# Kernel tuning notes

Measured on AMD Instinct MI355X. Metric: run time of the kernel, lower is better.

The kernel has to match this reference:

```python
"""Two layers of a hybrid decoder trunk with three parallel causal token mixers.

Each layer: h = RMSNorm(x); one combined input projection of h is split into
  A) multi-scale retention (RetNet, chunkwise-recurrent form, rotary q/k, per-head GroupNorm),
  B) forgetting attention (FoX: softmax attention with cumulative log-forget-gate bias), swept in 128-query blocks,
  C) multi-scale causal pooling (PoolFormer: trailing means over 2/4/8/16 positions minus identity,
     per-group linear map, per-channel scale),
each branch multiplied by its own SiLU gate path, projected to D_MODEL, merged with per-channel
sigmoid gates computed from h (one gate per branch), then one output projection and a residual add.
A final RMSNorm follows the last layer.

Inputs: x (BATCH, SEQ, D_MODEL) float32 plus per-layer stacked parameters.
Output: (BATCH, SEQ, D_MODEL).
"""
import jax, jax.numpy as jnp
from jax import lax
import numpy as np

D_MODEL = 2048
BATCH = 8
SEQ = 2048
DEPTH = 2

HEAD_DIM = 128
RET_WIDTH = D_MODEL // 2
N_RET_HEADS = RET_WIDTH // HEAD_DIM
FOX_WIDTH = D_MODEL // 2
N_FOX_HEADS = FOX_WIDTH // HEAD_DIM
POOL_WIDTH = D_MODEL // 2
POOL_WINDOWS = (2, 4, 8, 16)
N_POOL_GROUPS = len(POOL_WINDOWS)
POOL_GROUP_DIM = POOL_WIDTH // N_POOL_GROUPS
N_BRANCH = 3
RET_CHUNK = 128
Q_BLOCK = 128
ROPE_THETA = 10000.0
EPS = 1e-6
NEG_INF = -1e30
C_IN = 4 * RET_WIDTH + 4 * FOX_WIDTH + N_FOX_HEADS + 2 * POOL_WIDTH + N_BRANCH * D_MODEL


def rms_norm(x, g):
    xf = x.astype(jnp.float32)
    y = xf * lax.rsqrt(jnp.mean(xf * xf, axis=-1, keepdims=True) + EPS)
    return (y * g.astype(jnp.float32)).astype(x.dtype)


def rotary(t, pos):
    half = t.shape[-1] // 2
    inv = ROPE_THETA ** (-jnp.arange(half, dtype=jnp.float32) / half)
    ang = pos.astype(jnp.float32)[:, None] * inv[None, :]
    cos = jnp.cos(ang)[None, :, None, :]
    sin = jnp.sin(ang)[None, :, None, :]
    t1, t2 = t[..., :half], t[..., half:]
    return jnp.concatenate([t1 * cos - t2 * sin, t1 * sin + t2 * cos], axis=-1)


def retention(q, k, v):
    '''Chunkwise-recurrent multi-scale retention. q,k: (B,S,H,dk), v: (B,S,H,dv), float32.'''
    bsz, s, h, dk = q.shape
    dv = v.shape[-1]
    n = s // RET_CHUNK
    pos = jnp.arange(s)
    q = rotary(q, pos)
    k = rotary(k, pos) * (dk ** -0.5)
    log_g = jnp.log1p(-jnp.exp2(-5.0 - jnp.arange(h, dtype=jnp.float32)))
    idx = jnp.arange(RET_CHUNK, dtype=jnp.float32)
    diff = idx[:, None] - idx[None, :]
    decay = jnp.where(diff >= 0, jnp.exp(log_g[:, None, None] * jnp.maximum(diff, 0.0)), 0.0)
    xi = jnp.exp(log_g[:, None] * (idx + 1.0))[None, :, :, None]
    zeta = jnp.exp(log_g[:, None] * (RET_CHUNK - 1.0 - idx))[None, :, :, None]
    g_chunk = jnp.exp(log_g * RET_CHUNK)[None, :, None, None]

    def chunks(t):
        return t.reshape(bsz, n, RET_CHUNK, h, t.shape[-1]).transpose(1, 0, 3, 2, 4)

    def step(state, qkv):
        qc, kc, vc = qkv
        inner = jnp.einsum('bhqd,bhkd->bhqk', qc, kc) * decay
        out = (jnp.einsum('bhqk,bhkv->bhqv', inner, vc)
               + jnp.einsum('bhqd,bhdv->bhqv', qc, state) * xi)
        state = g_chunk * state + jnp.einsum('bhkd,bhkv->bhdv', kc * zeta, vc)
        return state, out

    state0 = jnp.zeros((bsz, h, dk, dv), jnp.float32)
    _, outs = lax.scan(step, state0, (chunks(q), chunks(k), chunks(v)))
    return outs.transpose(1, 0, 3, 2, 4).reshape(bsz, s, h, dv)


def head_group_norm(y, g):
    mu = jnp.mean(y, axis=-1, keepdims=True)
    var = jnp.mean(jnp.square(y - mu), axis=-1, keepdims=True)
    yn = (y - mu) * lax.rsqrt(var + EPS)
    return yn * g.astype(jnp.float32).reshape(y.shape[-2], y.shape[-1])


def forgetting_attention(q, k, v, f_logit):
    '''FoX attention. q,k,v: (B,S,H,d) float32; f_logit: (B,S,H). Causal, 128-query blocks.'''
    bsz, s, h, d = q.shape
    n = s // Q_BLOCK
    scale = d ** -0.5
    c = jnp.cumsum(jax.nn.log_sigmoid(f_logit), axis=1).transpose(0, 2, 1)
    qh = q.transpose(0, 2, 1, 3)
    kh = k.transpose(0, 2, 1, 3)
    vh = v.transpose(0, 2, 1, 3)
    qb = qh.reshape(bsz, h, n, Q_BLOCK, d).transpose(2, 0, 1, 3, 4)
    cb = c.reshape(bsz, h, n, Q_BLOCK).transpose(2, 0, 1, 3)
    qpos = jnp.arange(s).reshape(n, Q_BLOCK)
    kpos = jnp.arange(s)

    def block(args):
        qi, ci, pi = args
        logits = (jnp.einsum('bhqd,bhkd->bhqk', qi, kh) * scale
                  + ci[..., None] - c[:, :, None, :])
        logits = jnp.where(pi[:, None] >= kpos[None, :], logits, NEG_INF)
        p = jax.nn.softmax(logits, axis=-1)
        return jnp.einsum('bhqk,bhkd->bhqd', p, vh)

    out = lax.map(block, (qb, cb, qpos))
    return out.transpose(1, 0, 3, 2, 4).reshape(bsz, s, h, d)


def pool_mixer(u, w_pool, pool_scale):
    '''Causal multi-scale pooling. u: (B,S,P) float32; w_pool: (G,Dg,Dg); pool_scale: (P,).'''
    bsz, s, p = u.shape
    cs = jnp.cumsum(u, axis=1)
    t = jnp.arange(s, dtype=jnp.float32) + 1.0
    groups = []
    for gi, w in enumerate(POOL_WINDOWS):
        sl = slice(gi * POOL_GROUP_DIM, (gi + 1) * POOL_GROUP_DIM)
        csg = cs[..., sl]
        prev = jnp.pad(csg, ((0, 0), (w, 0), (0, 0)))[:, :s]
        mean = (csg - prev) / jnp.minimum(t, float(w))[None, :, None]
        groups.append(mean - u[..., sl])
    pooled = jnp.stack(groups, axis=2)
    mixed = jnp.einsum('bsgc,gcd->bsgd', pooled, w_pool.astype(jnp.float32)).reshape(bsz, s, p)
    return mixed * pool_scale.astype(jnp.float32)


def hybrid_layer(x, norm_g, w_in, ret_gn_g, fox_b_f, pool_w, pool_scale,
                 w_ret_branch, w_fox_branch, w_pool_branch, w_out):
    bsz, s, _ = x.shape
    h = rms_norm(x, norm_g)
    proj = jnp.matmul(h, w_in).astype(jnp.float32)
    sizes = [RET_WIDTH] * 4 + [FOX_WIDTH] * 4 + [N_FOX_HEADS] + [POOL_WIDTH] * 2 + [D_MODEL] * N_BRANCH
    cuts = np.cumsum(sizes)[:-1].tolist()
    (rq, rk, rv, rz, fq, fk, fv, fz, ff, pu, pz, ga, gb, gc) = jnp.split(proj, cuts, axis=-1)

    hs = (bsz, s, N_RET_HEADS, HEAD_DIM)
    y_ret = retention(rq.reshape(hs), rk.reshape(hs), rv.reshape(hs))
    y_ret = head_group_norm(y_ret, ret_gn_g).reshape(bsz, s, RET_WIDTH) * jax.nn.silu(rz)

    hs = (bsz, s, N_FOX_HEADS, HEAD_DIM)
    f_logit = ff + fox_b_f.astype(jnp.float32)
    y_fox = forgetting_attention(fq.reshape(hs), fk.reshape(hs), fv.reshape(hs), f_logit)
    y_fox = y_fox.reshape(bsz, s, FOX_WIDTH) * jax.nn.silu(fz)

    y_pool = pool_mixer(pu, pool_w, pool_scale) * jax.nn.silu(pz)

    merged = (jax.nn.sigmoid(ga) * jnp.matmul(y_ret, w_ret_branch.astype(jnp.float32))
              + jax.nn.sigmoid(gb) * jnp.matmul(y_fox, w_fox_branch.astype(jnp.float32))
              + jax.nn.sigmoid(gc) * jnp.matmul(y_pool, w_pool_branch.astype(jnp.float32)))
    out = jnp.matmul(merged, w_out.astype(jnp.float32))
    return x + out.astype(x.dtype)


def setup_inputs(seed: int = 0) -> dict:
    key = jax.random.key(seed)
    ks = jax.random.split(key, 13)
    f32 = jnp.float32
    x = jax.random.normal(ks[0], (BATCH, SEQ, D_MODEL), f32)
    norm_g = 1.0 + 0.02 * jax.random.normal(ks[1], (DEPTH, D_MODEL), f32)
    w_in = jax.random.normal(ks[2], (DEPTH, D_MODEL, C_IN), f32) * (D_MODEL ** -0.5)
    ret_gn_g = 1.0 + 0.02 * jax.random.normal(ks[3], (DEPTH, RET_WIDTH), f32)
    fox_b_f = 2.0 + 0.5 * jax.random.normal(ks[4], (DEPTH, N_FOX_HEADS), f32)
    pool_w = jax.random.normal(ks[5], (DEPTH, N_POOL_GROUPS, POOL_GROUP_DIM, POOL_GROUP_DIM), f32) * (POOL_GROUP_DIM ** -0.5)
    pool_scale = 1.0 + 0.02 * jax.random.normal(ks[6], (DEPTH, POOL_WIDTH), f32)
    w_ret_branch = jax.random.normal(ks[7], (DEPTH, RET_WIDTH, D_MODEL), f32) * (RET_WIDTH ** -0.5)
    w_fox_branch = jax.random.normal(ks[8], (DEPTH, FOX_WIDTH, D_MODEL), f32) * (FOX_WIDTH ** -0.5)
    w_pool_branch = jax.random.normal(ks[9], (DEPTH, POOL_WIDTH, D_MODEL), f32) * (POOL_WIDTH ** -0.5)
    w_out = jax.random.normal(ks[10], (DEPTH, D_MODEL, D_MODEL), f32) * (D_MODEL ** -0.5)
    final_g = 1.0 + 0.02 * jax.random.normal(ks[11], (D_MODEL,), f32)
    return {'x': x, 'norm_g': norm_g, 'w_in': w_in, 'ret_gn_g': ret_gn_g, 'fox_b_f': fox_b_f,
            'pool_w': pool_w, 'pool_scale': pool_scale, 'w_ret_branch': w_ret_branch,
            'w_fox_branch': w_fox_branch, 'w_pool_branch': w_pool_branch, 'w_out': w_out,
            'final_g': final_g}


def reference(x, norm_g, w_in, ret_gn_g, fox_b_f, pool_w, pool_scale,
              w_ret_branch, w_fox_branch, w_pool_branch, w_out, final_g):
    for layer in range(DEPTH):
        x = hybrid_layer(x, norm_g[layer], w_in[layer], ret_gn_g[layer], fox_b_f[layer],
                         pool_w[layer], pool_scale[layer], w_ret_branch[layer],
                         w_fox_branch[layer], w_pool_branch[layer], w_out[layer])
    return rms_norm(x, final_g)
```

## Files before the change

### kernel.hip

```cpp
#include <hip/hip_runtime.h>
#include <hip/hip_cooperative_groups.h>
#include <cstdio>
#include <cstdint>
namespace cg = cooperative_groups;
#ifndef PHM
#define PHM 255
#endif
#ifndef PHC2
#define PHC2 7
#endif
#ifndef REPM
#define REPM 0
#endif

#define LAS __attribute__((address_space(3)))
typedef unsigned short bf16_t;
typedef short bf16x8 __attribute__((ext_vector_type(8)));
typedef float f32x4 __attribute__((ext_vector_type(4)));
typedef float f32x16 __attribute__((ext_vector_type(16)));
typedef unsigned u32x4 __attribute__((ext_vector_type(4)));
typedef unsigned u32x2 __attribute__((ext_vector_type(2)));

constexpr int BATCH = 8, SEQ = 2048, DM = 2048, M = BATCH * SEQ, NH = 8, CIN = 16392, NP = 16384, DEPTH = 2;
constexpr int COL_RQ = 0, COL_RK = 1024, COL_RV = 2048, COL_RZ = 3072, COL_FQ = 4096, COL_FK = 5120, COL_FV = 6144, COL_FZ = 7168,
// ... 150 lines not shown
    __device__ __forceinline__ const char* a_ptr(const Unit& u) const { return (const char*)(A + (size_t)u.pm * 256 * lda); }
    __device__ __forceinline__ const char* b_ptr(const Unit& u) const { return (const char*)(Bt + (size_t)u.pn * 256 * ldb); }
};
struct SchedProj {
    const bf16_t* A; const bf16_t* Bt; int lda, ldb, nM, nN, G, c;
    __device__ __forceinline__ bool next(int i, Unit& u) const {
        if (G != 256) { const int L = i * G + c; if (L >= nM * nN) return false; pg8::tile_of(L, nM, nN, u.pm, u.pn); u.aux = 0; return true; }
        if (i >= 16) return false;
        const int x = c & 7; u.pm = 8 * x + ((c >> 3) & 7); u.pn = 4 * ((i + 2 * x) & 15) + (c >> 6); u.aux = 0; return true; }
    __device__ __forceinline__ const char* a_ptr(const Unit& u) const { return (const char*)(A + (size_t)u.pm * 256 * lda); }
    __device__ __forceinline__ const char* b_ptr(const Unit& u) const { return (const char*)(Bt + (size_t)u.pn * 256 * ldb); }
};
struct SchedMerge {
    const bf16_t* Y; const bf16_t* W; int G, c;
    __device__ __forceinline__ bool next(int i, Unit& u) const { const int j = i / 3, br = i - 3 * j; const int L = j * G + c; if (L >= 512) return false; pg8::tile_of(L, 64, 8, u.pm, u.pn); u.aux = br; return true; }
    __device__ __forceinline__ const char* a_ptr(const Unit& u) const { return (const char*)(Y + (size_t)u.pm * 256 * 3072 + u.aux * 1024); }
    __device__ __forceinline__ const char* b_ptr(const Unit& u) const { return (const char*)(W + (size_t)u.aux * 2048 * 1024 + (size_t)u.pn * 256 * 1024); }
};
struct SchedPool {
    const bf16_t* P; const bf16_t* W; int G, c;
    __device__ __forceinline__ bool next(int i, Unit& u) const { const int L = i * G + c; if (L >= 256) return false; u.pm = L >> 2; u.pn = L & 3; u.aux = 0; return true; }
    __device__ __forceinline__ const char* a_ptr(const Unit& u) const { return (const char*)(P + (size_t)u.pm * 256 * 1024 + u.pn * 256); }
    __device__ __forceinline__ const char* b_ptr(const Unit& u) const { return (const char*)(W + (size_t)u.pn * 65536); }
};

struct EpiProj {
    static constexpr bool PERM = true;
    bf16_t* P; const float* rope;
    __device__ __forceinline__ bool operator()(f32x4 (&acc)[2][2][4][2], const Unit& u, int wr, int wc, int fr, int fq) const {
        asm volatile("" : "+v"(fr), "+v"(fq));
        const int row0 = u.pm * 256 + wr * 64 + fr, col0 = u.pn * 256 + wc * 32 + 8 * fq;
        const int pn = u.pn;
        int mode;
        if (pn < 4) mode = 3; else if (pn < 8) mode = 4; else if (pn < 16) mode = 0; else if (pn < 20) mode = 5; else if (pn < 40) mode = 0; else mode = 2;
        const int j0 = wc * 16 + 4 * fq;
#pragma unroll
        for (int ai = 0; ai < 2; ++ai) {
            f32x4 csa[4], csb[4];
#pragma unroll
            for (int m = 0; m < 4; ++m) { csa[m] = (f32x4){1.f, 0.f, 1.f, 0.f}; csb[m] = csa[m]; }
            if (mode == 3 || mode == 4) {
#pragma unroll
                for (int m = 0; m < 4; ++m) { const float* tp = rope + ((size_t)((row0 + ai * 128 + m * 16) & (SEQ - 1)) * 64 + j0) * 2; csa[m] = *(const f32x4*)tp; csb[m] = *(const f32x4*)(tp + 4); }
                asm volatile("" : "+v"(csa[0]), "+v"(csa[1]), "+v"(csa[2]), "+v"(csa[3]), "+v"(csb[0]), "+v"(csb[1]), "+v"(csb[2]), "+v"(csb[3]));
            }
#pragma unroll
            for (int m = 0; m < 4; ++m) {
                const int row = row0 + ai * 128 + m * 16;
                bf16_t* rowp = P + (size_t)row * NP + col0;
                const f32x4 cs0 = csa[m], cs1 = csb[m];
#pragma unroll
                for (int bj = 0; bj < 2; ++bj) {
                    f32x4 v0 = acc[ai][bj][m][0], v1 = acc[ai][bj][m][1];
                    if (mode == 1) {
#pragma unroll
                        for (int j = 0; j < 4; ++j) { v0[j] = fast_silu(v0[j]); v1[j] = fast_silu(v1[j]); }
                    } else if (mode == 2) {
#pragma unroll
                        for (int j = 0; j < 4; ++j) { v0[j] = __builtin_amdgcn_exp2f(fminf(fmaxf(v0[j], -60.f), 60.f) * -LOG2E); v1[j] = __builtin_amdgcn_exp2f(fminf(fmaxf(v1[j], -60.f), 60.f) * -LOG2E); }
                    } else if (mode == 3 || mode == 4) {
                        const float sc = (mode == 4) ? 0.08838834764831845f : 1.0f;
                        f32x4 o0, o1;
                        o0[0] = (v0[0] * cs0[0] - v0[1] * cs0[1]) * sc; o0[1] = (v0[0] * cs0[1] + v0[1] * cs0[0]) * sc;
                        o0[2] = (v0[2] * cs0[2] - v0[3] * cs0[3]) * sc; o0[3] = (v0[2] * cs0[3] + v0[3] * cs0[2]) * sc;
                        o1[0] = (v1[0] * cs1[0] - v1[1] * cs1[1]) * sc; o1[1] = (v1[0] * cs1[1] + v1[1] * cs1[0]) * sc;
                        o1[2] = (v1[2] * cs1[2] - v1[3] * cs1[3]) * sc; o1[3] = (v1[2] * cs1[3] + v1[3] * cs1[2]) * sc;
                        v0 = o0; v1 = o1;
                    } else if (mode == 5) { v0 = v0 * (0.08838834764831845f * LOG2E); v1 = v1 * (0.08838834764831845f * LOG2E); }
                    u32x4 w; w.x = pk2(v0[0], v0[1]); w.y = pk2(v0[2], v0[3]); w.z = pk2(v1[0], v1[1]); w.w = pk2(v1[2], v1[3]);
                    *(u32x4*)(rowp + bj * 128) = w;
                }
            }
        }
        return true;
    }
};
struct EpiPool {
    static constexpr bool PERM = true;
    const bf16_t* P; bf16_t* Y; const float* scale;
    __device__ __forceinline__ bool operator()(f32x4 (&acc)[2][2][4][2], const Unit& u, int wr, int wc, int fr, int fq) const {
        asm volatile("" : "+v"(fr), "+v"(fq));
        const int row0 = u.pm * 256 + wr * 64 + fr, col0 = u.pn * 256 + wc * 32 + 8 * fq;
        f32x4 sc[2][2];
#pragma unroll
        for (int bj = 0; bj < 2; ++bj) { sc[bj][0] = *(const f32x4*)(scale + col0 + bj * 128); sc[bj][1] = *(const f32x4*)(scale + col0 + bj * 128 + 4); }
#pragma unroll
        for (int ai = 0; ai < 2; ++ai) {
            u32x4 z[4][2];
#pragma unroll
            for (int m = 0; m < 4; ++m)
#pragma unroll
                for (int bj = 0; bj < 2; ++bj) z[m][bj] = *(const u32x4*)((const char*)P + (unsigned)(((row0 + ai * 128 + m * 16) * NP + COL_PZ + col0 + bj * 128) * 2));
            asm volatile("" : "+v"(z[0][0]), "+v"(z[0][1]), "+v"(z[1][0]), "+v"(z[1][1]), "+v"(z[2][0]), "+v"(z[2][1]), "+v"(z[3][0]), "+v"(z[3][1]));
#pragma unroll
            for (int m = 0; m < 4; ++m)
#pragma unroll
                for (int bj = 0; bj < 2; ++bj) {
                    const u32x4 zz = z[m][bj];
                    const f32x4 v0 = acc[ai][bj][m][0] * sc[bj][0], v1 = acc[ai][bj][m][1] * sc[bj][1];
                    u32x4 w; w.x = pk2(v0[0] * fast_silu(bflo(zz.x)), v0[1] * fast_silu(bfhi(zz.x))); w.y = pk2(v0[2] * fast_silu(bflo(zz.y)), v0[3] * fast_silu(bfhi(zz.y)));
                    w.z = pk2(v1[0] * fast_silu(bflo(zz.z)), v1[1] * fast_silu(bfhi(zz.z))); w.w = pk2(v1[2] * fast_silu(bflo(zz.w)), v1[3] * fast_silu(bfhi(zz.w)));
                    *(u32x4*)((char*)Y + (unsigned)(((row0 + ai * 128 + m * 16) * 3072 + 2048 + col0 + bj * 128) * 2)) = w;
                }
        }
        return true;
    }
};
struct EpiMerge {
    static constexpr bool PERM = true;
    const bf16_t* P; bf16_t* O;
    __device__ __forceinline__ bool operator()(f32x4 (&acc)[2][2][4][2], const Unit& u, int wr, int wc, int fr, int fq) const {
        asm volatile("" : "+v"(fr), "+v"(fq));
        const int row0 = u.pm * 256 + wr * 64 + fr, col0 = u.pn * 256 + wc * 32 + 8 * fq;
        const int br = u.aux;
        const int cnum = (br == 0) ? COL_GA : (br == 1) ? COL_GB : COL_GC;
        const int cden = (br == 0) ? COL_GB : COL_GC;
#pragma unroll
        for (int ai = 0; ai < 2; ++ai)
#pragma unroll
            for (int mp = 0; mp < 2; ++mp) {
                u32x4 gn[2][2], gd[2][2];
#pragma unroll
                for (int mm = 0; mm < 2; ++mm)
#pragma unroll
                    for (int bj = 0; bj < 2; ++bj) { const bf16_t* prow = P + (size_t)(row0 + ai * 128 + (2 * mp + mm) * 16) * NP + col0 + bj * 128;
                        gn[mm][bj] = *(const u32x4*)(prow + cnum); gd[mm][bj] = *(const u32x4*)(prow + cden); }
                asm volatile("" : "+v"(gn[0][0]), "+v"(gn[0][1]), "+v"(gn[1][0]), "+v"(gn[1][1]), "+v"(gd[0][0]), "+v"(gd[0][1]), "+v"(gd[1][0]), "+v"(gd[1][1]));
#pragma unroll
                for (int mm = 0; mm < 2; ++mm)
#pragma unroll
                    for (int bj = 0; bj < 2; ++bj) {
                        const int m = 2 * mp + mm; const u32x4 g = gn[mm][bj], d = gd[mm][bj];
                        f32x4 f0 = (f32x4){bflo(g.x), bfhi(g.x), bflo(g.y), bfhi(g.y)}, f1 = (f32x4){bflo(g.z), bfhi(g.z), bflo(g.w), bfhi(g.w)};
#pragma unroll
                        for (int j = 0; j < 4; ++j) { f0[j] = __builtin_amdgcn_rcpf(1.0f + f0[j]); f1[j] = __builtin_amdgcn_rcpf(1.0f + f1[j]); }
                        if (br < 2) {
                            f0[0] *= 1.0f + bflo(d.x); f0[1] *= 1.0f + bfhi(d.x); f0[2] *= 1.0f + bflo(d.y); f0[3] *= 1.0f + bfhi(d.y);
                            f1[0] *= 1.0f + bflo(d.z); f1[1] *= 1.0f + bfhi(d.z); f1[2] *= 1.0f + bflo(d.w); f1[3] *= 1.0f + bfhi(d.w);
                        }
                        acc[ai][bj][m][0] = acc[ai][bj][m][0] * f0; acc[ai][bj][m][1] = acc[ai][bj][m][1] * f1;
                        if (br == 2) {
                            const f32x4 v0 = acc[ai][bj][m][0], v1 = acc[ai][bj][m][1];
                            u32x4 w; w.x = pk2(v0[0], v0[1]); w.y = pk2(v0[2], v0[3]); w.z = pk2(v1[0], v1[1]); w.w = pk2(v1[2], v1[3]);
                            *(u32x4*)(O + (size_t)(row0 + ai * 128 + m * 16) * DM + col0 + bj * 128) = w;
                        }
                    }
            }
        return br == 2;
    }
};
struct EpiOut {
    static constexpr bool PERM = false;
    const float* xin; float* xout;
    __device__ __forceinline__ bool operator()(f32x4 (&acc)[2][2][4][2], const Unit& u, int wr, int wc, int fr, int fq) const {
        asm volatile("" : "+v"(fr), "+v"(fq));
        const int row0 = u.pm * 256 + wr * 64 + fr, col0 = u.pn * 256 + wc * 32 + 4 * fq;
#pragma unroll
        for (int ai = 0; ai < 2; ++ai)
#pragma unroll
            for (int mp = 0; mp < 2; ++mp) {
                f32x4 xo[2][2][2];
#pragma unroll
                for (int mm = 0; mm < 2; ++mm)
#pragma unroll
                    for (int bj = 0; bj < 2; ++bj)
#pragma unroll
                        for (int n = 0; n < 2; ++n) xo[mm][bj][n] = *(const f32x4*)(xin + (size_t)(row0 + ai * 128 + (2 * mp + mm) * 16) * DM + col0 + bj * 128 + n * 16);
                asm volatile("" : "+v"(xo[0][0][0]), "+v"(xo[0][0][1]), "+v"(xo[0][1][0]), "+v"(xo[0][1][1]), "+v"(xo[1][0][0]), "+v"(xo[1][0][1]), "+v"(xo[1][1][0]), "+v"(xo[1][1][1]));
#pragma unroll
                for (int mm = 0; mm < 2; ++mm)
#pragma unroll
// ... 197 lines not shown
            for (int j = 0; j < 8; ++j) vn[j] = *((const f32x4*)(xin + (size_t)(m + NGW) * DM) + lane + 64 * j);
        }
        const float rstd = 1.0f / sqrtf(wave_sum(ss) * (1.0f / DM) + EPS);
        float fa[8];
#pragma unroll
        for (int o = 0; o < 8; ++o) fa[o] = 0.f;
        u32x2* o8 = (u32x2*)(H + (size_t)m * DM) + lane;
#pragma unroll
        for (int j = 0; j < 8; ++j) {
            const f32x4 hv = v[j] * rstd * gv[j];
            u32x2 w; w.x = pk2(hv.x, hv.y); w.y = pk2(hv.z, hv.w); o8[64 * j] = w;
#pragma unroll
            for (int i = 0; i < 4; ++i) {
                const LAS float* wp = wff + ((j * 4 + i) * 64 + lane) * 8;
                const f32x4 wa = *(const LAS f32x4*)wp, wb = *(const LAS f32x4*)(wp + 4);
                const float hh = hv[i];
                fa[0] += hh * wa.x; fa[1] += hh * wa.y; fa[2] += hh * wa.z; fa[3] += hh * wa.w;
                fa[4] += hh * wb.x; fa[5] += hh * wb.y; fa[6] += hh * wb.z; fa[7] += hh * wb.w;
            }
            asm volatile("" ::: "memory");
        }
        float mine = 0.f;
#pragma unroll
        for (int o = 0; o < 8; ++o) { const float t = wave_sum(fa[o]); mine = (lane == o) ? t : mine; }
        if (lane < 8) { const float xl = mine + bf[lane]; lsig[(size_t)m * 8 + lane] = fminf(xl, 0.f) - log1pf(__expf(-fabsf(xl))); }
    }
    __syncthreads();
}

__device__ __forceinline__ int swap23(int t) { return (t & ~12) | ((t & 4) << 1) | ((t & 8) >> 1); }
__device__ __forceinline__ int tswz(int row) { return ((row >> 3) ^ (row & 7)) & 15; }
__device__ __forceinline__ int timg(int row, int pos) { return row * 256 + ((((pos >> 3) ^ tswz(row)) << 4) | ((pos & 7) << 1)); }

template <bool RET>
__device__ __forceinline__ void c1_chunk_unit(const Params& p, LAS unsigned char* lds, int layer, int unit) {
    const int tid = tid_l(), lane = tid & 63, wave = __builtin_amdgcn_readfirstlane(tid >> 6);
    const int bh = unit >> 4, c = unit & 15, b = bh >> 3, h = bh & 7;
    const bf16_t* PROJ = (const bf16_t*)(p.ws + WS_PROJ);
    const size_t tok0 = (size_t)b * SEQ + c * 128;
    LAS unsigned char* VtL = lds; LAS unsigned char* KtL = lds + 32768;
    const float lg2 = log1pf(-exp2f(-5.0f - (float)h)) * LOG2E;
    {
        const int T = tid >> 4, ch = tid & 15, pos0 = swap23(4 * T);
        const bf16_t* src = PROJ + (tok0 + 4 * T) * NP + h * 128 + ch * 8;
        u32x4 vv[4], kv[4];
#pragma unroll
        for (int j = 0; j < 4; ++j) { vv[j] = *(const u32x4*)(src + (size_t)j * NP + (RET ? COL_RV : COL_FV)); if (RET) kv[j] = *(const u32x4*)(src + (size_t)j * NP + COL_RK); }
#pragma unroll
        for (int e = 0; e < 4; ++e) {
            const unsigned w0 = vv[0][e], w1 = vv[1][e], w2 = vv[2][e], w3 = vv[3][e];
            u32x2 lo, hi; lo.x = (w0 & 0xffffu) | (w1 << 16); lo.y = (w2 & 0xffffu) | (w3 << 16); hi.x = (w0 >> 16) | (w1 & 0xffff0000u); hi.y = (w2 >> 16) | (w3 & 0xffff0000u);
            *(LAS u32x2*)(VtL + timg(ch * 8 + 2 * e, pos0)) = lo;
            *(LAS u32x2*)(VtL + timg(ch * 8 + 2 * e + 1, pos0)) = hi;
        }
        if (RET) {
            float z[4];
#pragma unroll
            for (int j = 0; j < 4; ++j) z[j] = __builtin_amdgcn_exp2f(lg2 * (float)(127 - (4 * T + j)));
#pragma unroll
            for (int e = 0; e < 4; ++e) {
                const unsigned w0 = kv[0][e], w1 = kv[1][e], w2 = kv[2][e], w3 = kv[3][e];
                u32x2 lo, hi; lo.x = pk2(bflo(w0) * z[0], bflo(w1) * z[1]); lo.y = pk2(bflo(w2) * z[2], bflo(w3) * z[3]);
                hi.x = pk2(bfhi(w0) * z[0], bfhi(w1) * z[1]); hi.y = pk2(bfhi(w2) * z[2], bfhi(w3) * z[3]);
                *(LAS u32x2*)(KtL + timg(ch * 8 + 2 * e, pos0)) = lo;
                *(LAS u32x2*)(KtL + timg(ch * 8 + 2 * e + 1, pos0)) = hi;
            }
        }
    }
    __syncthreads();
    bf16_t* VT = (bf16_t*)(p.ws + (RET ? WS_VTR : WS_VTF));
#pragma unroll
    for (int i = 0; i < 4; ++i) {
        const int pc = tid + 512 * i, d = pc >> 4, ch = pc & 15;
        const u32x4 w = *(const LAS u32x4*)(VtL + d * 256 + ((ch ^ tswz(d)) << 4));
        *(u32x4*)(VT + ((size_t)bh * 128 + d) * SEQ + c * 128 + ch * 8) = w;
    }
    if (RET) {
        const int l31 = lane & 31, hh = lane >> 5;
        const int bv = wave >> 1, bk0 = 2 * (wave & 1);
        f32x16 a0 = {}, a1 = {};
        const int rv = 32 * bv + l31, rk0 = 32 * bk0 + l31, rk1 = rk0 + 32;
#pragma unroll
        for (int s = 0; s < 8; ++s) {
            const int chunk = 2 * s + hh;
            const bf16x8 A = *(const LAS bf16x8*)(VtL + rv * 256 + ((chunk ^ tswz(rv)) << 4));
            const bf16x8 B0 = *(const LAS bf16x8*)(KtL + rk0 * 256 + ((chunk ^ tswz(rk0)) << 4));
            const bf16x8 B1 = *(const LAS bf16x8*)(KtL + rk1 * 256 + ((chunk ^ tswz(rk1)) << 4));
            a0 = __builtin_amdgcn_mfma_f32_32x32x16_bf16(A, B0, a0, 0, 0, 0);
            a1 = __builtin_amdgcn_mfma_f32_32x32x16_bf16(A, B1, a1, 0, 0, 0);
        }
        float* ST = (float*)(p.ws + WS_STATE) + (size_t)unit * 16384;
#pragma unroll
        for (int r = 0; r < 16; ++r) {
            const int dv = 32 * bv + (r & 3) + 8 * (r >> 2) + 4 * hh;
            ST[dv * 128 + 32 * bk0 + l31] = a0[r];
            ST[dv * 128 + 32 * bk0 + 32 + l31] = a1[r];
        }
    }
    __syncthreads();
}

template <int W>
__device__ __forceinline__ void pooled_rows(const bf16_t* PROJ, bf16_t* PO, int r0, int col) {
    constexpr int NL = 8 + W - 1;
    const int t0 = r0 & (SEQ - 1);
    u32x4 L[NL];
#pragma unroll
    for (int j = 0; j < NL; ++j) { const int dt = j - (W - 1); L[j] = (t0 + dt >= 0) ? *(const u32x4*)(PROJ + (size_t)(r0 + dt) * NP + COL_PU + col) : (u32x4){0u, 0u, 0u, 0u}; }
    float s[8];
#pragma unroll
    for (int e = 0; e < 8; ++e) s[e] = 0.f;
#pragma unroll
    for (int j = 0; j < W - 1; ++j) { s[0] += bflo(L[j].x); s[1] += bfhi(L[j].x); s[2] += bflo(L[j].y); s[3] += bfhi(L[j].y); s[4] += bflo(L[j].z); s[5] += bfhi(L[j].z); s[6] += bflo(L[j].w); s[7] += bfhi(L[j].w); }
#pragma unroll
    for (int k = 0; k < 8; ++k) {
        const u32x4 nw = L[k + W - 1];
        s[0] += bflo(nw.x); s[1] += bfhi(nw.x); s[2] += bflo(nw.y); s[3] += bfhi(nw.y); s[4] += bflo(nw.z); s[5] += bfhi(nw.z); s[6] += bflo(nw.w); s[7] += bfhi(nw.w);
        const int n = (t0 + k + 1 < W) ? (t0 + k + 1) : W;
        const float inv = 1.0f / (float)n;
        u32x4 o;
        o.x = pk2(s[0] * inv - bflo(nw.x), s[1] * inv - bfhi(nw.x)); o.y = pk2(s[2] * inv - bflo(nw.y), s[3] * inv - bfhi(nw.y));
        o.z = pk2(s[4] * inv - bflo(nw.z), s[5] * inv - bfhi(nw.z)); o.w = pk2(s[6] * inv - bflo(nw.w), s[7] * inv - bfhi(nw.w));
        *(u32x4*)(PO + (size_t)(r0 + k) * 1024 + col) = o;
        const u32x4 od = L[k];
        s[0] -= bflo(od.x); s[1] -= bfhi(od.x); s[2] -= bflo(od.y); s[3] -= bfhi(od.y); s[4] -= bflo(od.z); s[5] -= bfhi(od.z); s[6] -= bflo(od.w); s[7] -= bfhi(od.w);
    }
}
__device__ __forceinline__ void c1_pooled_unit(const Params& p, int unit) {
    const int tid = tid_l(), lane = tid & 63, w8 = __builtin_amdgcn_readfirstlane(tid >> 6);
    const bf16_t* PROJ = (const bf16_t*)(p.ws + WS_PROJ);
    bf16_t* PO = (bf16_t*)(p.ws + WS_POOLED);
    const int g = w8 & 3, col = g * 256 + (lane & 31) * 8;
    const int strip = (w8 >> 2) * 2 + (lane >> 5);
#pragma unroll 1
    for (int pass = 0; pass < 2; ++pass) {
        const int r0 = unit * 64 + strip * 16 + pass * 8;
        if (g == 0) pooled_rows<2>(PROJ, PO, r0, col);
        else if (g == 1) pooled_rows<4>(PROJ, PO, r0, col);
        else if (g == 2) pooled_rows<8>(PROJ, PO, r0, col);
        else pooled_rows<16>(PROJ, PO, r0, col);
    }
}

__device__ __forceinline__ void c1_cumsum_unit(const Params& p, int b) {
    const int tid = tid_l(), lane = tid & 63, h = tid >> 6;
    const float* lsig = (const float*)(p.ws + WS_LSIG) + ((size_t)b * SEQ + lane) * 8 + h;
    float* cum = (float*)(p.ws + WS_CUM) + (size_t)(b * 8 + h) * SEQ + lane;
    float v[32];
#pragma unroll
    for (int i = 0; i < 32; ++i) v[i] = lsig[(size_t)i * 64 * 8];
    float carry = 0.f;
#pragma unroll
    for (int i = 0; i < 32; ++i) {
        float inc = v[i];
#pragma unroll
        for (int o = 1; o < 64; o <<= 1) { const float t = __shfl_up(inc, o); if (lane >= o) inc += t; }
        inc += carry;
        cum[i * 64] = inc * LOG2E;
        carry = __shfl(inc, 63);
    }
}

__device__ __forceinline__ void phase_c1(LAS unsigned char* lds, int layer) {
    const Params p = loadp(); int G, bx, vcu; geom(G, bx, vcu); layer = launder_s(layer);
    constexpr int NU = 1024 + 1024 + 256 + 8;
    for (int u = vcu; u < NU; u += G) {
        if (u < 1024) c1_chunk_unit<true>(p, lds, layer, u);
        else if (u < 2048) c1_chunk_unit<false>(p, lds, layer, u - 1024);
        else if (u < 2304) c1_pooled_unit(p, u - 2048);
        else c1_cumsum_unit(p, u - 2304);
    }
}

__device__ __forceinline__ void phase_c1b() {
    const Params p = loadp(); int G, bx, vcu; geom(G, bx, vcu);
    const float* ST = (const float*)(p.ws + WS_STATE);
    bf16_t* SC = (bf16_t*)(p.ws + WS_STATEC);
    for (int idx = vcu * NTHREADS + tid_l(); idx < 64 * 4096; idx += G * NTHREADS) {
        const int bh = idx >> 12, e4 = idx & 4095, h = bh & 7;
        const float gch = exp2f(log1pf(-exp2f(-5.0f - (float)h)) * LOG2E * 128.0f);
        const size_t off0 = (size_t)bh * 16 * 16384 + e4 * 4;
        f32x4 sv[15];
#pragma unroll
        for (int c = 0; c < 15; ++c) sv[c] = *(const f32x4*)(ST + off0 + (size_t)c * 16384);
        f32x4 run = (f32x4){0.f, 0.f, 0.f, 0.f};
#pragma unroll
        for (int c = 1; c < 16; ++c) {
            run = run * gch + sv[c - 1];
            u32x2 w; w.x = pk2(run.x, run.y); w.y = pk2(run.z, run.w);
            *(u32x2*)(SC + off0 + (size_t)c * 16384) = w;
        }
    }
}

__device__ __forceinline__ bf16x8 pack8(const f32x16& v, int base) {
    u32x4 w; w.x = pk2(v[base + 0], v[base + 1]); w.y = pk2(v[base + 2], v[base + 3]); w.z = pk2(v[base + 4], v[base + 5]); w.w = pk2(v[base + 6], v[base + 7]);
    return __builtin_bit_cast(bf16x8, w);
}

__device__ __forceinline__ void attn_block(const Params& p, LAS unsigned char* lds, int bh, int qb) {
    const int tid = tid_l(), lane = tid & 63, w = __builtin_amdgcn_readfirstlane(tid >> 6), l31 = lane & 31, hh = lane >> 5;
    const int b = bh >> 3, h = bh & 7;
    const bf16_t* PROJ = (const bf16_t*)(p.ws + WS_PROJ);
// ... 77 lines not shown
                    const float mnew = fmaxf(mrun, mx);
                    const float alpha = __builtin_amdgcn_exp2f(mrun - mnew);
                    mrun = mnew; lrun *= alpha;
                    O0 = O0 * alpha; O1 = O1 * alpha; O2 = O2 * alpha; O3 = O3 * alpha;
                }
                float ps = 0.f;
#pragma unroll
                for (int r = 0; r < 16; ++r) { S0[r] = __builtin_amdgcn_exp2f(S0[r] - mrun); S1[r] = __builtin_amdgcn_exp2f(S1[r] - mrun); ps += S0[r] + S1[r]; }
                lrun += ps;
                const bf16x8 P00 = pack8(S0, 0), P01 = pack8(S0, 8), P10 = pack8(S1, 0), P11 = pack8(S1, 8);
                LAS unsigned char* vb = buf + 16384;
#define ATT_PVQ(q, PX) do { \
                const bf16x8 V0_ = *(const LAS bf16x8*)(vb + vaddr[q]), V1_ = *(const LAS bf16x8*)(vb + vaddr[q] + 4096), V2_ = *(const LAS bf16x8*)(vb + vaddr[q] + 8192), V3_ = *(const LAS bf16x8*)(vb + vaddr[q] + 12288); \
                O0 = __builtin_amdgcn_mfma_f32_32x32x16_bf16(V0_, PX, O0, 0, 0, 0); O1 = __builtin_amdgcn_mfma_f32_32x32x16_bf16(V1_, PX, O1, 0, 0, 0); \
                O2 = __builtin_amdgcn_mfma_f32_32x32x16_bf16(V2_, PX, O2, 0, 0, 0); O3 = __builtin_amdgcn_mfma_f32_32x32x16_bf16(V3_, PX, O3, 0, 0, 0); } while (0)
                ATT_PVQ(0, P00); ATT_PVQ(1, P01); ATT_PVQ(2, P10); ATT_PVQ(3, P11);
#undef ATT_PVQ
            }
        }
        bnext2 = bcur; bcur = (bcur == 65536) ? 0 : bcur + 32768;
    }
#undef ATT_ISSUE
    const float ltot = lrun + __shfl_xor(lrun, 32);
    const float inv = __builtin_amdgcn_rcpf(ltot);
    const size_t grow = rowbase + qrow;
    const bf16_t* zp = PROJ + grow * NP + COL_FZ + h * 128 + 4 * hh;
    bf16_t* yp = Y + grow * 3072 + 1024 + h * 128 + 4 * hh;
    u32x2 zz[16];
#pragma unroll
    for (int i = 0; i < 16; ++i) zz[i] = *(const u32x2*)(zp + 32 * (i >> 2) + 8 * (i & 3));
    asm volatile("" : "+v"(zz[0]), "+v"(zz[1]), "+v"(zz[2]), "+v"(zz[3]), "+v"(zz[4]), "+v"(zz[5]), "+v"(zz[6]), "+v"(zz[7]));
    asm volatile("" : "+v"(zz[8]), "+v"(zz[9]), "+v"(zz[10]), "+v"(zz[11]), "+v"(zz[12]), "+v"(zz[13]), "+v"(zz[14]), "+v"(zz[15]));
#define ATT_ST(OX, db) do { _Pragma("unroll") for (int g = 0; g < 4; ++g) { const u32x2 z = zz[4 * (db) + g]; u32x2 o; \
        o.x = pk2(OX[4 * g + 0] * inv * fast_silu(bflo(z.x)), OX[4 * g + 1] * inv * fast_silu(bfhi(z.x))); o.y = pk2(OX[4 * g + 2] * inv * fast_silu(bflo(z.y)), OX[4 * g + 3] * inv * fast_silu(bfhi(z.y))); \
        *(u32x2*)(yp + 32 * (db) + 8 * g) = o; } } while (0)
    ATT_ST(O0, 0); ATT_ST(O1, 1); ATT_ST(O2, 2); ATT_ST(O3, 3);
#undef ATT_ST
    __syncthreads();
}

__device__ __forceinline__ void ret_out_unit(const Params& p, int layer, int unit, int gq) {
    const int lane = tid_l() & 63, l31 = lane & 31, hh = lane >> 5;
    const int bh = unit >> 4, c = unit & 15, b = bh >> 3, h = bh & 7;
    const bf16_t* PROJ = (const bf16_t*)(p.ws + WS_PROJ);
    const bf16_t* VTR = (const bf16_t*)(p.ws + WS_VTR) + (size_t)bh * 128 * SEQ + c * 128;
    const bf16_t* SC = (const bf16_t*)(p.ws + WS_STATEC) + (size_t)unit * 16384;
    bf16_t* Y = (bf16_t*)(p.ws + WS_Y);
    const size_t tok0 = (size_t)b * SEQ + c * 128;
    const int ql = 32 * gq + l31;
    const float lg2 = log1pf(-exp2f(-5.0f - (float)h)) * LOG2E;
    bf16x8 Qf[8];
    { const bf16_t* qp = PROJ + (tok0 + ql) * NP + COL_RQ + h * 128 + 8 * hh;
#pragma unroll
      for (int ks = 0; ks < 8; ++ks) Qf[ks] = *(const bf16x8*)(qp + 16 * ks); }
    f32x16 O0 = {}, O1 = {}, O2 = {}, O3 = {};
#define PIN8(X) asm volatile("" : "+v"(X[0]), "+v"(X[1]), "+v"(X[2]), "+v"(X[3]), "+v"(X[4]), "+v"(X[5]), "+v"(X[6]), "+v"(X[7]))
    if (c > 0) {
        const bf16_t* sp = SC + (size_t)l31 * 128 + 8 * hh;
#pragma unroll
        for (int kh = 0; kh < 2; ++kh) {
            bf16x8 Fa[8], Fb[8];
#pragma unroll
            for (int k4 = 0; k4 < 4; ++k4) { const int ks = 4 * kh + k4;
                Fa[2 * k4] = *(const bf16x8*)(sp + 0 * 4096 + 16 * ks); Fa[2 * k4 + 1] = *(const bf16x8*)(sp + 1 * 4096 + 16 * ks);
                Fb[2 * k4] = *(const bf16x8*)(sp + 2 * 4096 + 16 * ks); Fb[2 * k4 + 1] = *(const bf16x8*)(sp + 3 * 4096 + 16 * ks); }
            PIN8(Fa); PIN8(Fb);
#pragma unroll
// ... 22 lines not shown
        for (int r = 0; r < 16; ++r) { const int key = 32 * kb + (r & 3) + 8 * (r >> 2) + 4 * hh; const int d = ql - key; S[r] = (d >= 0) ? S[r] * __builtin_amdgcn_exp2f(lg2 * (float)d) : 0.f; }
        const bf16x8 P0 = pack8(S, 0), P1 = pack8(S, 8);
        PIN8(Vf);
        O0 = __builtin_amdgcn_mfma_f32_32x32x16_bf16(Vf[0], P0, O0, 0, 0, 0); O1 = __builtin_amdgcn_mfma_f32_32x32x16_bf16(Vf[2], P0, O1, 0, 0, 0);
        O2 = __builtin_amdgcn_mfma_f32_32x32x16_bf16(Vf[4], P0, O2, 0, 0, 0); O3 = __builtin_amdgcn_mfma_f32_32x32x16_bf16(Vf[6], P0, O3, 0, 0, 0);
        O0 = __builtin_amdgcn_mfma_f32_32x32x16_bf16(Vf[1], P1, O0, 0, 0, 0); O1 = __builtin_amdgcn_mfma_f32_32x32x16_bf16(Vf[3], P1, O1, 0, 0, 0);
        O2 = __builtin_amdgcn_mfma_f32_32x32x16_bf16(Vf[5], P1, O2, 0, 0, 0); O3 = __builtin_amdgcn_mfma_f32_32x32x16_bf16(Vf[7], P1, O3, 0, 0, 0);
    }
#undef PIN8
    float s1 = 0.f;
#pragma unroll
    for (int r = 0; r < 16; ++r) s1 += (O0[r] + O1[r]) + (O2[r] + O3[r]);
    s1 += __shfl_xor(s1, 32);
    const float mean = s1 * (1.0f / 128.0f);
    float s2 = 0.f;
#pragma unroll
    for (int r = 0; r < 16; ++r) { const float a = O0[r] - mean, bq = O1[r] - mean, cq = O2[r] - mean, dq = O3[r] - mean; s2 += (a * a + bq * bq) + (cq * cq + dq * dq); }
    s2 += __shfl_xor(s2, 32);
    const float rstd = 1.0f / sqrtf(s2 * (1.0f / 128.0f) + EPS);
    const float* gn = p.ret_gn_g + (size_t)layer * 1024 + h * 128 + 4 * hh;
    const size_t grow = tok0 + ql;
    const bf16_t* zp = PROJ + grow * NP + COL_RZ + h * 128 + 4 * hh;
    bf16_t* yp = Y + grow * 3072 + h * 128 + 4 * hh;
    u32x2 zz[16];
#pragma unroll
    for (int i = 0; i < 16; ++i) zz[i] = *(const u32x2*)(zp + 32 * (i >> 2) + 8 * (i & 3));
    f32x4 gg[8];
#pragma unroll
    for (int i = 0; i < 8; ++i) gg[i] = *(const f32x4*)(gn + 32 * (i >> 2) + 8 * (i & 3));
    asm volatile("" : "+v"(zz[0]), "+v"(zz[1]), "+v"(zz[2]), "+v"(zz[3]), "+v"(zz[4]), "+v"(zz[5]), "+v"(zz[6]), "+v"(zz[7]));
    asm volatile("" : "+v"(zz[8]), "+v"(zz[9]), "+v"(zz[10]), "+v"(zz[11]), "+v"(zz[12]), "+v"(zz[13]), "+v"(zz[14]), "+v"(zz[15]));
    asm volatile("" : "+v"(gg[0]), "+v"(gg[1]), "+v"(gg[2]), "+v"(gg[3]), "+v"(gg[4]), "+v"(gg[5]), "+v"(gg[6]), "+v"(gg[7]));
#define RET_ST(OX, db, GG) do { _Pragma("unroll") for (int g = 0; g < 4; ++g) { const u32x2 z = zz[4 * (db) + g]; const f32x4 gq_ = GG[4 * ((db) & 1) + g]; u32x2 o; \
        o.x = pk2((OX[4 * g + 0] - mean) * rstd * gq_.x * fast_silu(bflo(z.x)), (OX[4 * g + 1] - mean) * rstd * gq_.y * fast_silu(bfhi(z.x))); \
        o.y = pk2((OX[4 * g + 2] - mean) * rstd * gq_.z * fast_silu(bflo(z.y)), (OX[4 * g + 3] - mean) * rstd * gq_.w * fast_silu(bfhi(z.y))); \
        *(u32x2*)(yp + 32 * (db) + 8 * g) = o; } } while (0)
    RET_ST(O0, 0, gg); RET_ST(O1, 1, gg);
#pragma unroll
    for (int i = 0; i < 8; ++i) gg[i] = *(const f32x4*)(gn + 64 + 32 * (i >> 2) + 8 * (i & 3));
    asm volatile("" : "+v"(gg[0]), "+v"(gg[1]), "+v"(gg[2]), "+v"(gg[3]), "+v"(gg[4]), "+v"(gg[5]), "+v"(gg[6]), "+v"(gg[7]));
    RET_ST(O2, 2, gg); RET_ST(O3, 3, gg);
#undef RET_ST
}

__device__ __forceinline__ void phase_c2(LAS unsigned char* lds, int layer) {
#if PHC2 & 1
    { const Params p = loadp(); int G, bx, vcu; geom(G, bx, vcu);
      for (int it = vcu; it < 256; it += G) { const int bh = it >> 2, i = it & 3; for (int k2 = 0; k2 < 2; ++k2) attn_block(p, lds, bh, k2 ? i : 7 - i); } }
#endif
#if PHC2 & 2
    { const Params p = loadp(); int G, bx, vcu; geom(G, bx, vcu); const int ly = launder_s(layer);
      const int wave = __builtin_amdgcn_readfirstlane(tid_l() >> 6);
      for (int it = vcu; it < 512; it += G) ret_out_unit(p, ly, 2 * it + (wave >> 2), wave & 3); }
#endif
    __syncthreads();
#if PHC2 & 4
    { const Params p = loadp(); int G, bx, vcu; geom(G, bx, vcu); const int ly = launder_s(layer);
      SchedPool S{(const bf16_t*)(p.ws + WS_POOLED), (const bf16_t*)(p.ws + WS_WPOOL), G, bx};
      EpiPool E{(const bf16_t*)(p.ws + WS_PROJ), (bf16_t*)(p.ws + WS_Y), p.pool_scale + (size_t)ly * 1024};
      pg8::gemm_phase<EpiPool, SchedPool>(lds, launder_s(256), 1024, 256, S, E); }
#endif
}

__device__ __forceinline__ void phase_final() {
    const Params p = loadp(); int G, bx, vcu; geom(G, bx, vcu);
    const int tid = tid_l(), lane = tid & 63, wave = tid >> 6;
    const int gw = vcu * NWAVES + wave, NGW = G * NWAVES;
    f32x4 gfin[8];
// ... 114 lines not shown
```

Before: 3.376 ms.

## Apply SiLU and sigmoid in projection epilogue; merge retention/FoX chunk transposes with load prefetch

The projection GEMM epilogue now applies SiLU to the gate columns and a sigmoid to the merge-gate columns. Consumers (pool, attention and retention stores, and the merge) therefore read ready-made gate values instead of recomputing SiLU or reciprocals per element. Phase C1 fuses the retention and FoX value-transpose units into one unit that stages both in LDS. It also software-prefetches the next unit's global loads while the current one finishes. This halves the unit count and hides load latency, at the cost of more LDS and registers per block.

```diff
diff --git a/kernel.hip b/kernel.hip
--- a/kernel.hip
+++ b/kernel.hip
@@ -206,7 +206,8 @@
         const int row0 = u.pm * 256 + wr * 64 + fr, col0 = u.pn * 256 + wc * 32 + 8 * fq;
         const int pn = u.pn;
         int mode;
-        if (pn < 4) mode = 3; else if (pn < 8) mode = 4; else if (pn < 16) mode = 0; else if (pn < 20) mode = 5; else if (pn < 40) mode = 0; else mode = 2;
+        if (pn < 4) mode = 3; else if (pn < 8) mode = 4; else if (pn < 12) mode = 0; else if (pn < 16) mode = 1; else if (pn < 20) mode = 5; else if (pn < 28) mode = 0;
+        else if (pn < 32) mode = 1; else if (pn < 36) mode = 0; else if (pn < 40) mode = 1; else mode = 2;
         const int j0 = wc * 16 + 4 * fq;
 #pragma unroll
         for (int ai = 0; ai < 2; ++ai) {
@@ -231,7 +232,7 @@
                         for (int j = 0; j < 4; ++j) { v0[j] = fast_silu(v0[j]); v1[j] = fast_silu(v1[j]); }
                     } else if (mode == 2) {
 #pragma unroll
-                        for (int j = 0; j < 4; ++j) { v0[j] = __builtin_amdgcn_exp2f(fminf(fmaxf(v0[j], -60.f), 60.f) * -LOG2E); v1[j] = __builtin_amdgcn_exp2f(fminf(fmaxf(v1[j], -60.f), 60.f) * -LOG2E); }
+                        for (int j = 0; j < 4; ++j) { v0[j] = fast_sigmoid(fminf(fmaxf(v0[j], -60.f), 60.f)); v1[j] = fast_sigmoid(fminf(fmaxf(v1[j], -60.f), 60.f)); }
                     } else if (mode == 3 || mode == 4) {
                         const float sc = (mode == 4) ? 0.08838834764831845f : 1.0f;
                         f32x4 o0, o1;
@@ -272,8 +273,8 @@
                 for (int bj = 0; bj < 2; ++bj) {
                     const u32x4 zz = z[m][bj];
                     const f32x4 v0 = acc[ai][bj][m][0] * sc[bj][0], v1 = acc[ai][bj][m][1] * sc[bj][1];
-                    u32x4 w; w.x = pk2(v0[0] * fast_silu(bflo(zz.x)), v0[1] * fast_silu(bfhi(zz.x))); w.y = pk2(v0[2] * fast_silu(bflo(zz.y)), v0[3] * fast_silu(bfhi(zz.y)));
-                    w.z = pk2(v1[0] * fast_silu(bflo(zz.z)), v1[1] * fast_silu(bfhi(zz.z))); w.w = pk2(v1[2] * fast_silu(bflo(zz.w)), v1[3] * fast_silu(bfhi(zz.w)));
+                    u32x4 w; w.x = pk2(v0[0] * bflo(zz.x), v0[1] * bfhi(zz.x)); w.y = pk2(v0[2] * bflo(zz.y), v0[3] * bfhi(zz.y));
+                    w.z = pk2(v1[0] * bflo(zz.z), v1[1] * bfhi(zz.z)); w.w = pk2(v1[2] * bflo(zz.w), v1[3] * bfhi(zz.w));
                     *(u32x4*)((char*)Y + (unsigned)(((row0 + ai * 128 + m * 16) * 3072 + 2048 + col0 + bj * 128) * 2)) = w;
                 }
         }
@@ -306,11 +307,9 @@
                     for (int bj = 0; bj < 2; ++bj) {
                         const int m = 2 * mp + mm; const u32x4 g = gn[mm][bj], d = gd[mm][bj];
                         f32x4 f0 = (f32x4){bflo(g.x), bfhi(g.x), bflo(g.y), bfhi(g.y)}, f1 = (f32x4){bflo(g.z), bfhi(g.z), bflo(g.w), bfhi(g.w)};
-#pragma unroll
-                        for (int j = 0; j < 4; ++j) { f0[j] = __builtin_amdgcn_rcpf(1.0f + f0[j]); f1[j] = __builtin_amdgcn_rcpf(1.0f + f1[j]); }
                         if (br < 2) {
-                            f0[0] *= 1.0f + bflo(d.x); f0[1] *= 1.0f + bfhi(d.x); f0[2] *= 1.0f + bflo(d.y); f0[3] *= 1.0f + bfhi(d.y);
-                            f1[0] *= 1.0f + bflo(d.z); f1[1] *= 1.0f + bfhi(d.z); f1[2] *= 1.0f + bflo(d.w); f1[3] *= 1.0f + bfhi(d.w);
+                            f0[0] *= __builtin_amdgcn_rcpf(bflo(d.x)); f0[1] *= __builtin_amdgcn_rcpf(bfhi(d.x)); f0[2] *= __builtin_amdgcn_rcpf(bflo(d.y)); f0[3] *= __builtin_amdgcn_rcpf(bfhi(d.y));
+                            f1[0] *= __builtin_amdgcn_rcpf(bflo(d.z)); f1[1] *= __builtin_amdgcn_rcpf(bfhi(d.z)); f1[2] *= __builtin_amdgcn_rcpf(bflo(d.w)); f1[3] *= __builtin_amdgcn_rcpf(bfhi(d.w));
                         }
                         acc[ai][bj][m][0] = acc[ai][bj][m][0] * f0; acc[ai][bj][m][1] = acc[ai][bj][m][1] * f1;
                         if (br == 2) {
@@ -574,72 +573,69 @@
 __device__ __forceinline__ int tswz(int row) { return ((row >> 3) ^ (row & 7)) & 15; }
 __device__ __forceinline__ int timg(int row, int pos) { return row * 256 + ((((pos >> 3) ^ tswz(row)) << 4) | ((pos & 7) << 1)); }
 
-template <bool RET>
-__device__ __forceinline__ void c1_chunk_unit(const Params& p, LAS unsigned char* lds, int layer, int unit) {
-    const int tid = tid_l(), lane = tid & 63, wave = __builtin_amdgcn_readfirstlane(tid >> 6);
+struct ChunkRegs { u32x4 kv[4], vv[4], fv[4]; };
+__device__ __forceinline__ void c1_chunk_load(const Params& p, int unit, int tid, ChunkRegs& R) {
     const int bh = unit >> 4, c = unit & 15, b = bh >> 3, h = bh & 7;
     const bf16_t* PROJ = (const bf16_t*)(p.ws + WS_PROJ);
-    const size_t tok0 = (size_t)b * SEQ + c * 128;
-    LAS unsigned char* VtL = lds; LAS unsigned char* KtL = lds + 32768;
+    const int T = tid >> 4, ch = tid & 15;
+    const bf16_t* src = PROJ + ((size_t)b * SEQ + c * 128 + 4 * T) * NP + h * 128 + ch * 8;
+#pragma unroll
+    for (int j = 0; j < 4; ++j) { R.kv[j] = *(const u32x4*)(src + (size_t)j * NP + COL_RK); R.vv[j] = *(const u32x4*)(src + (size_t)j * NP + COL_RV); R.fv[j] = *(const u32x4*)(src + (size_t)j * NP + COL_FV); }
+}
+__device__ __forceinline__ void c1_chunk_stage(LAS unsigned char* lds, int unit, int tid, const ChunkRegs& R) {
+    const int h = (unit >> 4) & 7;
+    const int T = tid >> 4, ch = tid & 15, pos0 = swap23(4 * T);
+    LAS unsigned char* VtL = lds; LAS unsigned char* KtL = lds + 32768; LAS unsigned char* VfL = lds + 65536;
     const float lg2 = log1pf(-exp2f(-5.0f - (float)h)) * LOG2E;
-    {
-        const int T = tid >> 4, ch = tid & 15, pos0 = swap23(4 * T);
-        const bf16_t* src = PROJ + (tok0 + 4 * T) * NP + h * 128 + ch * 8;
-        u32x4 vv[4], kv[4];
-#pragma unroll
-        for (int j = 0; j < 4; ++j) { vv[j] = *(const u32x4*)(src + (size_t)j * NP + (RET ? COL_RV : COL_FV)); if (RET) kv[j] = *(const u32x4*)(src + (size_t)j * NP + COL_RK); }
-#pragma unroll
-        for (int e = 0; e < 4; ++e) {
-            const unsigned w0 = vv[0][e], w1 = vv[1][e], w2 = vv[2][e], w3 = vv[3][e];
-            u32x2 lo, hi; lo.x = (w0 & 0xffffu) | (w1 << 16); lo.y = (w2 & 0xffffu) | (w3 << 16); hi.x = (w0 >> 16) | (w1 & 0xffff0000u); hi.y = (w2 >> 16) | (w3 & 0xffff0000u);
-            *(LAS u32x2*)(VtL + timg(ch * 8 + 2 * e, pos0)) = lo;
-            *(LAS u32x2*)(VtL + timg(ch * 8 + 2 * e + 1, pos0)) = hi;
-        }
-        if (RET) {
-            float z[4];
-#pragma unroll
-            for (int j = 0; j < 4; ++j) z[j] = __builtin_amdgcn_exp2f(lg2 * (float)(127 - (4 * T + j)));
-#pragma unroll
-            for (int e = 0; e < 4; ++e) {
-                const unsigned w0 = kv[0][e], w1 = kv[1][e], w2 = kv[2][e], w3 = kv[3][e];
-                u32x2 lo, hi; lo.x = pk2(bflo(w0) * z[0], bflo(w1) * z[1]); lo.y = pk2(bflo(w2) * z[2], bflo(w3) * z[3]);
-                hi.x = pk2(bfhi(w0) * z[0], bfhi(w1) * z[1]); hi.y = pk2(bfhi(w2) * z[2], bfhi(w3) * z[3]);
-                *(LAS u32x2*)(KtL + timg(ch * 8 + 2 * e, pos0)) = lo;
-                *(LAS u32x2*)(KtL + timg(ch * 8 + 2 * e + 1, pos0)) = hi;
-            }
-        }
-    }
-    __syncthreads();
-    bf16_t* VT = (bf16_t*)(p.ws + (RET ? WS_VTR : WS_VTF));
+    float z[4];
+#pragma unroll
+    for (int j = 0; j < 4; ++j) z[j] = __builtin_amdgcn_exp2f(lg2 * (float)(127 - (4 * T + j)));
+#pragma unroll
+    for (int e = 0; e < 4; ++e) {
+        { const unsigned w0 = R.vv[0][e], w1 = R.vv[1][e], w2 = R.vv[2][e], w3 = R.vv[3][e];
+          u32x2 lo, hi; lo.x = (w0 & 0xffffu) | (w1 << 16); lo.y = (w2 & 0xffffu) | (w3 << 16); hi.x = (w0 >> 16) | (w1 & 0xffff0000u); hi.y = (w2 >> 16) | (w3 & 0xffff0000u);
+          *(LAS u32x2*)(VtL + timg(ch * 8 + 2 * e, pos0)) = lo; *(LAS u32x2*)(VtL + timg(ch * 8 + 2 * e + 1, pos0)) = hi; }
+        { const unsigned w0 = R.fv[0][e], w1 = R.fv[1][e], w2 = R.fv[2][e], w3 = R.fv[3][e];
+          u32x2 lo, hi; lo.x = (w0 & 0xffffu) | (w1 << 16); lo.y = (w2 & 0xffffu) | (w3 << 16); hi.x = (w0 >> 16) | (w1 & 0xffff0000u); hi.y = (w2 >> 16) | (w3 & 0xffff0000u);
+          *(LAS u32x2*)(VfL + timg(ch * 8 + 2 * e, pos0)) = lo; *(LAS u32x2*)(VfL + timg(ch * 8 + 2 * e + 1, pos0)) = hi; }
+        { const unsigned w0 = R.kv[0][e], w1 = R.kv[1][e], w2 = R.kv[2][e], w3 = R.kv[3][e];
+          u32x2 lo, hi; lo.x = pk2(bflo(w0) * z[0], bflo(w1) * z[1]); lo.y = pk2(bflo(w2) * z[2], bflo(w3) * z[3]);
+          hi.x = pk2(bfhi(w0) * z[0], bfhi(w1) * z[1]); hi.y = pk2(bfhi(w2) * z[2], bfhi(w3) * z[3]);
+          *(LAS u32x2*)(KtL + timg(ch * 8 + 2 * e, pos0)) = lo; *(LAS u32x2*)(KtL + timg(ch * 8 + 2 * e + 1, pos0)) = hi; }
+    }
+}
+__device__ __forceinline__ void c1_chunk_finish(const Params& p, LAS unsigned char* lds, int unit, int tid) {
+    const int lane = tid & 63, wave = __builtin_amdgcn_readfirstlane(tid >> 6);
+    const int bh = unit >> 4, c = unit & 15;
+    LAS unsigned char* VtL = lds; LAS unsigned char* KtL = lds + 32768; LAS unsigned char* VfL = lds + 65536;
+    bf16_t* VTR = (bf16_t*)(p.ws + WS_VTR); bf16_t* VTF = (bf16_t*)(p.ws + WS_VTF);
 #pragma unroll
     for (int i = 0; i < 4; ++i) {
-        const int pc = tid + 512 * i, d = pc >> 4, ch = pc & 15;
-        const u32x4 w = *(const LAS u32x4*)(VtL + d * 256 + ((ch ^ tswz(d)) << 4));
-        *(u32x4*)(VT + ((size_t)bh * 128 + d) * SEQ + c * 128 + ch * 8) = w;
-    }
-    if (RET) {
-        const int l31 = lane & 31, hh = lane >> 5;
-        const int bv = wave >> 1, bk0 = 2 * (wave & 1);
-        f32x16 a0 = {}, a1 = {};
-        const int rv = 32 * bv + l31, rk0 = 32 * bk0 + l31, rk1 = rk0 + 32;
-#pragma unroll
-        for (int s = 0; s < 8; ++s) {
-            const int chunk = 2 * s + hh;
-            const bf16x8 A = *(const LAS bf16x8*)(VtL + rv * 256 + ((chunk ^ tswz(rv)) << 4));
-            const bf16x8 B0 = *(const LAS bf16x8*)(KtL + rk0 * 256 + ((chunk ^ tswz(rk0)) << 4));
-            const bf16x8 B1 = *(const LAS bf16x8*)(KtL + rk1 * 256 + ((chunk ^ tswz(rk1)) << 4));
-            a0 = __builtin_amdgcn_mfma_f32_32x32x16_bf16(A, B0, a0, 0, 0, 0);
-            a1 = __builtin_amdgcn_mfma_f32_32x32x16_bf16(A, B1, a1, 0, 0, 0);
-        }
-        float* ST = (float*)(p.ws + WS_STATE) + (size_t)unit * 16384;
-#pragma unroll
-        for (int r = 0; r < 16; ++r) {
-            const int dv = 32 * bv + (r & 3) + 8 * (r >> 2) + 4 * hh;
-            ST[dv * 128 + 32 * bk0 + l31] = a0[r];
-            ST[dv * 128 + 32 * bk0 + 32 + l31] = a1[r];
-        }
-    }
-    __syncthreads();
+        const int pc = tid + 512 * i, d = pc >> 4, ch = pc & 15; const int lo = d * 256 + ((ch ^ tswz(d)) << 4);
+        const u32x4 w = *(const LAS u32x4*)(VtL + lo), f = *(const LAS u32x4*)(VfL + lo);
+        const size_t go = ((size_t)bh * 128 + d) * SEQ + c * 128 + ch * 8;
+        *(u32x4*)(VTR + go) = w; *(u32x4*)(VTF + go) = f;
+    }
+    const int l31 = lane & 31, hh = lane >> 5;
+    const int bv = wave >> 1, bk0 = 2 * (wave & 1);
+    f32x16 a0 = {}, a1 = {};
+    const int rv = 32 * bv + l31, rk0 = 32 * bk0 + l31, rk1 = rk0 + 32;
+#pragma unroll
+    for (int s = 0; s < 8; ++s) {
+        const int chunk = 2 * s + hh;
+        const bf16x8 A = *(const LAS bf16x8*)(VtL + rv * 256 + ((chunk ^ tswz(rv)) << 4));
+        const bf16x8 B0 = *(const LAS bf16x8*)(KtL + rk0 * 256 + ((chunk ^ tswz(rk0)) << 4));
+        const bf16x8 B1 = *(const LAS bf16x8*)(KtL + rk1 * 256 + ((chunk ^ tswz(rk1)) << 4));
+        a0 = __builtin_amdgcn_mfma_f32_32x32x16_bf16(A, B0, a0, 0, 0, 0);
+        a1 = __builtin_amdgcn_mfma_f32_32x32x16_bf16(A, B1, a1, 0, 0, 0);
+    }
+    float* ST = (float*)(p.ws + WS_STATE) + (size_t)unit * 16384;
+#pragma unroll
+    for (int r = 0; r < 16; ++r) {
+        const int dv = 32 * bv + (r & 3) + 8 * (r >> 2) + 4 * hh;
+        ST[dv * 128 + 32 * bk0 + l31] = a0[r];
+        ST[dv * 128 + 32 * bk0 + 32 + l31] = a1[r];
+    }
 }
 
 template <int W>
@@ -704,13 +700,27 @@
 }
 
 __device__ __forceinline__ void phase_c1(LAS unsigned char* lds, int layer) {
-    const Params p = loadp(); int G, bx, vcu; geom(G, bx, vcu); layer = launder_s(layer);
-    constexpr int NU = 1024 + 1024 + 256 + 8;
-    for (int u = vcu; u < NU; u += G) {
-        if (u < 1024) c1_chunk_unit<true>(p, lds, layer, u);
-        else if (u < 2048) c1_chunk_unit<false>(p, lds, layer, u - 1024);
-        else if (u < 2304) c1_pooled_unit(p, u - 2048);
-        else c1_cumsum_unit(p, u - 2304);
+    const Params p = loadp(); int G, bx, vcu; geom(G, bx, vcu);
+    const int tid = tid_l();
+    {
+        int u = vcu;
+        if (u < 1024) {
+            ChunkRegs R; c1_chunk_load(p, u, tid, R);
+            for (;;) {
+                c1_chunk_stage(lds, u, tid, R);
+                __syncthreads();
+                const int un = u + G;
+                if (un < 1024) c1_chunk_load(p, un, tid, R);
+                c1_chunk_finish(p, lds, u, tid);
+                __syncthreads();
+                if (un >= 1024) break;
+                u = un;
+            }
+        }
+    }
+    for (int u = vcu; u < 256 + 8; u += G) {
+        if (u < 256) c1_pooled_unit(p, u);
+        else c1_cumsum_unit(p, u - 256);
     }
 }
 
@@ -854,7 +864,7 @@
     asm volatile("" : "+v"(zz[0]), "+v"(zz[1]), "+v"(zz[2]), "+v"(zz[3]), "+v"(zz[4]), "+v"(zz[5]), "+v"(zz[6]), "+v"(zz[7]));
     asm volatile("" : "+v"(zz[8]), "+v"(zz[9]), "+v"(zz[10]), "+v"(zz[11]), "+v"(zz[12]), "+v"(zz[13]), "+v"(zz[14]), "+v"(zz[15]));
 #define ATT_ST(OX, db) do { _Pragma("unroll") for (int g = 0; g < 4; ++g) { const u32x2 z = zz[4 * (db) + g]; u32x2 o; \
-        o.x = pk2(OX[4 * g + 0] * inv * fast_silu(bflo(z.x)), OX[4 * g + 1] * inv * fast_silu(bfhi(z.x))); o.y = pk2(OX[4 * g + 2] * inv * fast_silu(bflo(z.y)), OX[4 * g + 3] * inv * fast_silu(bfhi(z.y))); \
+        o.x = pk2(OX[4 * g + 0] * inv * bflo(z.x), OX[4 * g + 1] * inv * bfhi(z.x)); o.y = pk2(OX[4 * g + 2] * inv * bflo(z.y), OX[4 * g + 3] * inv * bfhi(z.y)); \
         *(u32x2*)(yp + 32 * (db) + 8 * g) = o; } } while (0)
     ATT_ST(O0, 0); ATT_ST(O1, 1); ATT_ST(O2, 2); ATT_ST(O3, 3);
 #undef ATT_ST
@@ -943,8 +953,8 @@
     asm volatile("" : "+v"(zz[8]), "+v"(zz[9]), "+v"(zz[10]), "+v"(zz[11]), "+v"(zz[12]), "+v"(zz[13]), "+v"(zz[14]), "+v"(zz[15]));
     asm volatile("" : "+v"(gg[0]), "+v"(gg[1]), "+v"(gg[2]), "+v"(gg[3]), "+v"(gg[4]), "+v"(gg[5]), "+v"(gg[6]), "+v"(gg[7]));
 #define RET_ST(OX, db, GG) do { _Pragma("unroll") for (int g = 0; g < 4; ++g) { const u32x2 z = zz[4 * (db) + g]; const f32x4 gq_ = GG[4 * ((db) & 1) + g]; u32x2 o; \
-        o.x = pk2((OX[4 * g + 0] - mean) * rstd * gq_.x * fast_silu(bflo(z.x)), (OX[4 * g + 1] - mean) * rstd * gq_.y * fast_silu(bfhi(z.x))); \
-        o.y = pk2((OX[4 * g + 2] - mean) * rstd * gq_.z * fast_silu(bflo(z.y)), (OX[4 * g + 3] - mean) * rstd * gq_.w * fast_silu(bfhi(z.y))); \
+        o.x = pk2((OX[4 * g + 0] - mean) * rstd * gq_.x * bflo(z.x), (OX[4 * g + 1] - mean) * rstd * gq_.y * bfhi(z.x)); \
+        o.y = pk2((OX[4 * g + 2] - mean) * rstd * gq_.z * bflo(z.y), (OX[4 * g + 3] - mean) * rstd * gq_.w * bfhi(z.y)); \
         *(u32x2*)(yp + 32 * (db) + 8 * g) = o; } } while (0)
     RET_ST(O0, 0, gg); RET_ST(O1, 1, gg);
 #pragma unroll
```

Result: no change. 3.370 ms (-0.2%).
